# Performance work log

Hardware: AMD Instinct MI355X
Metric: run time of the kernel (lower is better)

Reference implementation:

```python
"""Hybrid decoder block (Hymba-style parallel head groups) over all positions.

Each layer:
  1. pre-RMSNorm -> ONE combined input projection whose columns are partitioned into
     [FoX q | FoX k | FoX v | FoX forget logits | RG-LRU input branch | RG-LRU gate branch]
     - head group A: forgetting attention (FoX), 8 heads x 128, QK-norm, logit bias
       c_t - c_s with c = cumsum(log sigmoid(forget logits)), causal, 128-query blocks
     - head group B: Griffin recurrent block, 1024 channels in 8 blocks of 128:
       width-4 causal depthwise conv -> RG-LRU (associative scan) -> * gelu(gate branch)
     per-group output RMSNorm (learned gains), concatenation, ONE output projection, residual add
  2. pre-RMSNorm -> cross-attention (4 heads x 128, QK-norm) into 256 memory tokens, residual add
  3. pre-RMSNorm -> dense SwiGLU FFN (hidden 5632), residual add

Inputs:  x (BATCH, SEQ, D_MODEL) f32, mem (BATCH, 256, D_MODEL) f32, per-layer parameters
         stacked along a leading DEPTH axis.
Output:  (BATCH, SEQ, D_MODEL)
"""
import math
import jax, jax.numpy as jnp
from jax import lax

D_MODEL = 2048
BATCH = 4
SEQ = 2048
DEPTH = 1

N_MEM = 256
HEAD_DIM = 128
FOX_HEADS = 8
FOX_W = FOX_HEADS * HEAD_DIM
LRU_W = D_MODEL - FOX_W
LRU_BLOCKS = 8
LRU_BLOCK = LRU_W // LRU_BLOCKS
LRU_C = 8.0
CONV_W = 4
MIX_W = FOX_W + LRU_W
IN_W = 3 * FOX_W + FOX_HEADS + 2 * LRU_W
XATT_HEADS = 4
XATT_W = XATT_HEADS * HEAD_DIM
FFN_HIDDEN = int(math.ceil((8 * D_MODEL / 3) / 256) * 256)
Q_BLOCK = 128
RMS_EPS = 1e-6

SPLITS = (FOX_W, 2 * FOX_W, 3 * FOX_W, 3 * FOX_W + FOX_HEADS, 3 * FOX_W + FOX_HEADS + LRU_W)


def rmsnorm(x, g):
    xf = x.astype(jnp.float32)
    y = xf * lax.rsqrt(jnp.mean(xf * xf, axis=-1, keepdims=True) + RMS_EPS)
    return (y * g.astype(jnp.float32)).astype(x.dtype)


def forgetting_attention(q, k, v, c):
    """q, k, v: (B, H, S, dh); c: (B, H, S) float32 cumulative log forget gates.
    logit[t, s] = q_t.k_s / sqrt(dh) + c_t - c_s for s <= t; swept over 128-query blocks."""
    B, H, S, dh = q.shape
    nb = S // Q_BLOCK
    scale = 1.0 / math.sqrt(dh)
    qb = q.reshape(B, H, nb, Q_BLOCK, dh).transpose(2, 0, 1, 3, 4)
    cb = c.reshape(B, H, nb, Q_BLOCK).transpose(2, 0, 1, 3)
    k_pos = jnp.arange(S)

    def one_block(args):
        q_i, c_i, i = args
        s = jnp.einsum('bhqd,bhkd->bhqk', q_i, k, preferred_element_type=jnp.float32) * scale
        s = s + c_i[..., None] - c[:, :, None, :]
        q_pos = i * Q_BLOCK + jnp.arange(Q_BLOCK)
        causal = k_pos[None, :] <= q_pos[:, None]
        s = jnp.where(causal, s, -jnp.inf)
        p = jax.nn.softmax(s, axis=-1)
        return jnp.einsum('bhqk,bhkd->bhqd', p.astype(v.dtype), v)

    o = lax.map(one_block, (qb, cb, jnp.arange(nb)))
    return o.transpose(1, 2, 0, 3, 4).reshape(B, H, S, dh)


def causal_depthwise_conv(u, w, b):
    """u: (B, S, C); w: (CONV_W, C), tap CONV_W-1 is the current position; b: (C,)."""
    S = u.shape[1]
    up = jnp.pad(u, ((0, 0), (CONV_W - 1, 0), (0, 0)))
    return b + sum(w[j] * up[:, j:j + S] for j in range(CONV_W))


def rg_lru(u, w_ra, b_ra, w_ri, b_ri, lam):
    """Real-gated linear recurrent unit. u: (B, S, LRU_W).
    r = sigmoid(blockdiag(W_a) u + b_a), i = sigmoid(blockdiag(W_x) u + b_x),
    log a = -LRU_C * r * softplus(-lam), h_t = a_t h_{t-1} + sqrt(1 - a_t^2) (i_t u_t)."""
    B, S, W = u.shape
    ub = u.reshape(B, S, LRU_BLOCKS, LRU_BLOCK)
    r = jax.nn.sigmoid(jnp.einsum('bsnc,ncd->bsnd', ub, w_ra).reshape(B, S, W) + b_ra)
    i = jax.nn.sigmoid(jnp.einsum('bsnc,ncd->bsnd', ub, w_ri).reshape(B, S, W) + b_ri)
    log_a = -LRU_C * r.astype(jnp.float32) * jax.nn.softplus(-lam.astype(jnp.float32))
    a = jnp.exp(log_a)
    b_in = jnp.sqrt(-jnp.expm1(2.0 * log_a)) * (i * u).astype(jnp.float32)

    def combine(left, right):
        a1, b1 = left
        a2, b2 = right
        return a1 * a2, a2 * b1 + b2

    _, h = lax.associative_scan(combine, (a, b_in), axis=1)
    return h.astype(u.dtype)


def setup_inputs(seed: int = 0) -> dict:
    key = jax.random.key(seed)
    ks = jax.random.split(key, 32)
    f32 = jnp.float32

    def nrm(k, shape, scale):
        return jax.random.normal(k, shape, f32) * scale

    def gain(k, shape):
        return 1.0 + 0.02 * jax.random.normal(k, shape, f32)

    L = DEPTH
    a_c = jax.random.uniform(ks[13], (L, LRU_W), f32, 0.9, 0.999)
    s_lam = a_c ** (1.0 / LRU_C)
    lam = jnp.log(s_lam) - jnp.log1p(-s_lam)
    return {
        "x": nrm(ks[0], (BATCH, SEQ, D_MODEL), 1.0),
        "mem": nrm(ks[1], (BATCH, N_MEM, D_MODEL), 1.0),
        "g_mix": gain(ks[2], (L, D_MODEL)),
        "w_in": nrm(ks[3], (L, D_MODEL, IN_W), D_MODEL ** -0.5),
        "b_f": jax.random.uniform(ks[4], (L, FOX_HEADS), f32, 3.0, 5.0),
        "g_q": gain(ks[5], (L, HEAD_DIM)),
        "g_k": gain(ks[6], (L, HEAD_DIM)),
        "conv_w": nrm(ks[7], (L, CONV_W, LRU_W), CONV_W ** -0.5),
        "conv_b": nrm(ks[8], (L, LRU_W), 0.02),
        "w_ra": nrm(ks[9], (L, LRU_BLOCKS, LRU_BLOCK, LRU_BLOCK), LRU_BLOCK ** -0.5),
        "b_ra": nrm(ks[10], (L, LRU_W), 0.02),
        "w_ri": nrm(ks[11], (L, LRU_BLOCKS, LRU_BLOCK, LRU_BLOCK), LRU_BLOCK ** -0.5),
        "b_ri": nrm(ks[12], (L, LRU_W), 0.02),
        "lam": lam,
        "g_fox_out": gain(ks[14], (L, FOX_W)),
        "g_lru_out": gain(ks[15], (L, LRU_W)),
        "w_out": nrm(ks[16], (L, MIX_W, D_MODEL), MIX_W ** -0.5),
        "g_xattn": gain(ks[17], (L, D_MODEL)),
        "g_mem": gain(ks[18], (L, D_MODEL)),
        "w_cq": nrm(ks[19], (L, D_MODEL, XATT_W), D_MODEL ** -0.5),
        "w_ckv": nrm(ks[20], (L, D_MODEL, 2 * XATT_W), D_MODEL ** -0.5),
        "g_cq": gain(ks[21], (L, HEAD_DIM)),
        "g_ck": gain(ks[22], (L, HEAD_DIM)),
        "w_co": nrm(ks[23], (L, XATT_W, D_MODEL), XATT_W ** -0.5),
        "g_ffn": gain(ks[24], (L, D_MODEL)),
        "w_gate_up": nrm(ks[25], (L, D_MODEL, 2 * FFN_HIDDEN), D_MODEL ** -0.5),
        "w_down": nrm(ks[26], (L, FFN_HIDDEN, D_MODEL), FFN_HIDDEN ** -0.5),
    }


def reference(x, mem, g_mix, w_in, b_f, g_q, g_k, conv_w, conv_b, w_ra, b_ra, w_ri, b_ri,
              lam, g_fox_out, g_lru_out, w_out, g_xattn, g_mem, w_cq, w_ckv, g_cq, g_ck,
              w_co, g_ffn, w_gate_up, w_down):
    B, S, _ = x.shape
    M = mem.shape[1]
    for l in range(DEPTH):
        h = rmsnorm(x, g_mix[l])
        proj = h @ w_in[l]
        q, k, v, f_logit, u, gate = jnp.split(proj, SPLITS, axis=-1)
        q = rmsnorm(q.reshape(B, S, FOX_HEADS, HEAD_DIM), g_q[l]).transpose(0, 2, 1, 3)
        k = rmsnorm(k.reshape(B, S, FOX_HEADS, HEAD_DIM), g_k[l]).transpose(0, 2, 1, 3)
        v = v.reshape(B, S, FOX_HEADS, HEAD_DIM).transpose(0, 2, 1, 3)
        log_f = jax.nn.log_sigmoid((f_logit + b_f[l]).astype(jnp.float32))
        c = lax.cumsum(log_f, axis=1).transpose(0, 2, 1)
        o_fox = forgetting_attention(q, k, v, c)
        o_fox = o_fox.transpose(0, 2, 1, 3).reshape(B, S, FOX_W)

        u = causal_depthwise_conv(u, conv_w[l], conv_b[l])
        y_lru = rg_lru(u, w_ra[l], b_ra[l], w_ri[l], b_ri[l], lam[l]) * jax.nn.gelu(gate)

        mix = jnp.concatenate([rmsnorm(o_fox, g_fox_out[l]), rmsnorm(y_lru, g_lru_out[l])], axis=-1)
        x = x + mix @ w_out[l]

        hq = rmsnorm(x, g_xattn[l])
        mn = rmsnorm(mem, g_mem[l])
        cq = rmsnorm((hq @ w_cq[l]).reshape(B, S, XATT_HEADS, HEAD_DIM), g_cq[l])
        ck, cv = jnp.split(mn @ w_ckv[l], 2, axis=-1)
        ck = rmsnorm(ck.reshape(B, M, XATT_HEADS, HEAD_DIM), g_ck[l])
        cv = cv.reshape(B, M, XATT_HEADS, HEAD_DIM)
        s = jnp.einsum('bshd,bmhd->bhsm', cq, ck, preferred_element_type=jnp.float32) / math.sqrt(HEAD_DIM)
        p = jax.nn.softmax(s, axis=-1)
        o_x = jnp.einsum('bhsm,bmhd->bshd', p.astype(cv.dtype), cv).reshape(B, S, XATT_W)
        x = x + o_x @ w_co[l]

        hf = rmsnorm(x, g_ffn[l])
        f_gate, f_up = jnp.split(hf @ w_gate_up[l], 2, axis=-1)
        x = x + (jax.nn.silu(f_gate) * f_up) @ w_down[l]
    return x
```

## Files before the change

kernel.hip:

```cpp
#include <hip/hip_runtime.h>
#include <hip/hip_bf16.h>
#include <hip/hip_cooperative_groups.h>
#include <cstdio>
#include <cstdint>
namespace cg = cooperative_groups;


template <int K> __device__ __forceinline__ float shx(float v) { static_assert(K < 32, "use sum32"); return __int_as_float(__builtin_amdgcn_ds_swizzle(__float_as_int(v), (K << 10) | 0x1f)); }
__device__ __forceinline__ float sum32(float v) { auto rr = __builtin_amdgcn_permlane32_swap(__float_as_uint(v), __float_as_uint(v), false, false); return __uint_as_float(rr[0]) + __uint_as_float(rr[1]); }
constexpr int WTAB_OFF = 147456 - 256, XBST_OFF = 147456 - 512;
__device__ __forceinline__ int hw_slot() { return (int)(__builtin_amdgcn_s_getreg((5 << 11) | 4) & 63u); }
__device__ __forceinline__ int my_tid() {
    const int slot = hw_slot();
    const int wave = __builtin_amdgcn_readfirstlane(*(volatile __attribute__((address_space(3))) int*)(unsigned)(WTAB_OFF + slot * 4));
    int l; asm volatile("v_mbcnt_lo_u32_b32 %0, -1, 0\n\tv_mbcnt_hi_u32_b32 %0, -1, %0" : "=v"(l));
    return wave * 64 + l;
}
namespace pg8 {
#define PG8_LAS __attribute__((address_space(3)))
typedef unsigned short bf16_t;
typedef short bf16x8 __attribute__((ext_vector_type(8)));
typedef float f32x4 __attribute__((ext_vector_type(4)));
typedef unsigned u32x4 __attribute__((ext_vector_type(4)));
constexpr int BM = 256, BK = 64, HALF = 128, HTB = HALF * BK * 2  , STAGE_BYTES = 8 * HTB, NXCD = 8, WGM = 8;
// ... 565 lines not shown
    for (int r = 0; r < 16; ++r) rli[r] = __builtin_amdgcn_rcpf(li_l[crow(r, hi)]);
    int r32e = r32, hie = hi; asm volatile("" : "+v"(r32e), "+v"(hie));
    char* Ob = (char*)cur.O; const unsigned ob0 = (unsigned)((wid * QBLK + 4 * hie) * ost + r32e) * 2u;
#pragma unroll
    for (int r = 0; r < 16; ++r) { const unsigned rowoff = ob0 + (unsigned)(((r & 3) + 8 * (r >> 2)) * ost * 2); float ss_ = 0.f;
#pragma unroll
        for (int d0 = 0; d0 < 4; ++d0) { const float v = o[d0][r] * rli[r]; ss_ += v * v;
            const float vn = shx<1>(v);
            if ((r32e & 1) == 0) *(unsigned*)(Ob + rowoff + d0 * 64) = cvtpk(v, vn); }
        if (HAS_SS) { ss_ += shx<1>(ss_); ss_ += shx<2>(ss_); ss_ += shx<4>(ss_); ss_ += shx<8>(ss_); ss_ += shx<16>(ss_);
            if (r32e == 0) *(float*)((char*)cur.SS + (unsigned)(wid * QBLK + 4 * hie + (r & 3) + 8 * (r >> 2)) * 32u) = ss_; }
        SBAR(); }
    if constexpr (F32) {
#pragma unroll
        for (int d0 = 0; d0 < 8; ++d0) S.qr[d0] = pack8(S.tq[2 * d0], S.tq[2 * d0 + 1]); }
    __syncthreads();
#undef RESC
#undef KBASE
#undef CBT
#undef ACT
#undef MASKT
#undef SEAM_K0
#undef HALF_STEP
}
#undef ROW
}

#define GAS __attribute__((address_space(1)))
#define LAS __attribute__((address_space(3)))
typedef unsigned short bf16;
typedef unsigned v4u __attribute__((ext_vector_type(4)));
typedef float f32x4 __attribute__((ext_vector_type(4)));
#define LDS_WAIT() asm volatile("s_waitcnt lgkmcnt(0)" ::: "memory")
#define VM_WAIT() asm volatile("s_waitcnt vmcnt(0)" ::: "memory")
__device__ __forceinline__ unsigned f2bf(float f) { unsigned u = __builtin_bit_cast(unsigned, f); return (u + 0x7fffu + ((u >> 16) & 1u)) >> 16; }
__device__ __forceinline__ unsigned pk2(float lo, float hi) { return f2bf(lo) | (f2bf(hi) << 16); }
__device__ __forceinline__ float bflo(unsigned w) { return __uint_as_float(w << 16); }
__device__ __forceinline__ float bfhi(unsigned w) { return __uint_as_float(w & 0xffff0000u); }

#ifndef LB2
#define LB2 2
#endif
#ifndef FOX_HAS_SS
#define FOX_HAS_SS false
#endif
#ifndef FOX_SS
#define FOX_SS (SSQF + ((size_t)b * SEQ + x * 256) * 8 + h)
#endif
#ifndef FOX_CB
#define FOX_CB CB_OFF
#endif
#ifndef USE_XB
#define USE_XB 1
#endif
#if USE_XB
#define GSYNC() xcd_barrier(xbar)
#else
#define GSYNC() grid.sync()
#endif
#ifndef REP
#define REP 0
#endif
#ifndef PH
#define PH 0x1ff
#endif
constexpr int NWAVES = 8, NTHR = 512;
constexpr int BATCH = 4, SEQ = 2048, DM = 2048, M = BATCH * SEQ, NMEM = 256, MMEM = BATCH * NMEM;
constexpr int FOXW = 1024, LRUW = 1024, INW = 5128, INWP = 5376, XW = 512, FFN = 5632;
constexpr float EPS = 1e-6f;
constexpr size_t MiB = 1u << 20;
constexpr size_t WS_WIN = 1 * MiB, WS_WOUT = 22 * MiB, WS_WCQ = 30 * MiB, WS_WCKV = 32 * MiB, WS_WCO = 36 * MiB, WS_WGU = 38 * MiB, WS_WDN = 82 * MiB, WS_WLRU = 104 * MiB;
constexpr size_t WS_XN = 105 * MiB, WS_MN = 137 * MiB, WS_Q = 141 * MiB, WS_K = 157 * MiB, WS_V = 173 * MiB, WS_U = 189 * MiB, WS_GG = 205 * MiB, WS_UC = 221 * MiB;
constexpr size_t WS_LF = 237 * MiB, WS_CK = 238 * MiB, WS_CV = 239 * MiB, WS_MIX = 240 * MiB, WS_SSQF = 272 * MiB, WS_SSQL = 273 * MiB, WS_X1 = 274 * MiB;
constexpr size_t WS_SSQ1 = 338 * MiB, WS_CQ = 339 * MiB, WS_SSQ2 = 347 * MiB, WS_END = 348 * MiB;
constexpr size_t WS_HL = WS_X1, WS_AC = WS_X1 + 16 * MiB, WS_ENDH = WS_SSQ2, WS_ENDA = WS_SSQ2 + 256 * 1024;
constexpr size_t WS_X1B = WS_XN  , WS_OX = WS_Q  , WS_X2B = WS_MIX  , WS_H = WS_Q  ;
constexpr int LDS_BYTES = 147456, RED_OFF = 131072, CB_OFF = 69632, WSUM_OFF = 77824;

__device__ __forceinline__ float wave_sum(float v) { v += shx<1>(v); v += shx<2>(v); v += shx<4>(v); v += shx<8>(v); v += shx<16>(v); return sum32(v); }
__device__ __forceinline__ void transpose_item(const float* W, int ldw, int k0, int srcn0, int nvalid, const float* ks, bf16* WT, int ldt, int drow0, LAS float* scr, int lane) {
    f32x4 v[8];
#pragma unroll
    for (int i = 0; i < 8; ++i) { const int kk = 8 * i + (lane >> 3), n4 = (lane & 7) * 4;
        v[i] = (n4 < nvalid) ? *(const GAS f32x4*)(W + (size_t)(k0 + kk) * ldw + srcn0 + n4) : (f32x4){0.f, 0.f, 0.f, 0.f}; }
#pragma unroll
    for (int i = 0; i < 8; ++i) { const int kk = 8 * i + (lane >> 3), n4 = (lane & 7) * 4; f32x4 x = v[i]; if (ks) x = x * ks[k0 + kk];
        LAS float* d = scr + kk * 33 + n4; d[0] = x.x; d[1] = x.y; d[2] = x.z; d[3] = x.w; }
    LDS_WAIT(); asm volatile("" ::: "memory");
    const int c = lane & 7;
#pragma unroll
    for (int j = 0; j < 4; ++j) { const int n = (lane >> 3) + 8 * j; const LAS float* s = scr + (8 * c) * 33 + n;
        v4u o; o.x = pk2(s[0 * 33], s[1 * 33]); o.y = pk2(s[2 * 33], s[3 * 33]); o.z = pk2(s[4 * 33], s[5 * 33]); o.w = pk2(s[6 * 33], s[7 * 33]);
        *(GAS v4u*)(WT + (size_t)(drow0 + n) * ldt + k0 + 8 * c) = o; }
    LDS_WAIT(); asm volatile("" ::: "memory");
}
__device__ __forceinline__ void rms_row_to_bf16(const float* xrow, const float* g, bf16* orow, int lane) {
    const GAS f32x4* xr = (const GAS f32x4*)xrow + lane; const GAS f32x4* gr = (const GAS f32x4*)g + lane;
    f32x4 v[8]; float s = 0.f;
#pragma unroll
    for (int j = 0; j < 8; ++j) { v[j] = xr[64 * j]; s += (v[j].x * v[j].x + v[j].y * v[j].y) + (v[j].z * v[j].z + v[j].w * v[j].w); }
    const float rstd = 1.0f / sqrtf(wave_sum(s) * (1.f / DM) + EPS);
    GAS unsigned long long* o8 = (GAS unsigned long long*)orow + lane;
#pragma unroll
    for (int j = 0; j < 8; ++j) { const f32x4 gg = gr[64 * j]; o8[64 * j] = (unsigned long long)pk2(v[j].x * rstd * gg.x, v[j].y * rstd * gg.y) | ((unsigned long long)pk2(v[j].z * rstd * gg.z, v[j].w * rstd * gg.w) << 32); }
}

#define XB_TMO      128
#define XB_XCNT(j)  (256  + 64 * (j))
#define XB_XSUB(j)  (1280 + 64 * (j))
#define XB_XGEN(j)  (2304 + 64 * (j))
#define XB_TOP      3328
#define XB_TOPGEN   3392
#define XCD_BAR_WORDS 3456
#define XB_SPIN_CAP (1u << 18)

__device__ __forceinline__ unsigned xb_ld(unsigned* p)              { return __hip_atomic_load(p, __ATOMIC_RELAXED, __HIP_MEMORY_SCOPE_AGENT); }
__device__ __forceinline__ unsigned xb_add(unsigned* p, unsigned v) { return __hip_atomic_fetch_add(p, v, __ATOMIC_RELAXED, __HIP_MEMORY_SCOPE_AGENT); }
__device__ __forceinline__ unsigned xb_xcc_id() { return (unsigned)__builtin_amdgcn_s_getreg((3 << 11) | 20) & 0xFu; }
#define XB_SPIN(cond, bar) do { unsigned _sp = 0; while (cond) { __builtin_amdgcn_s_sleep(1); \
    if ((++_sp & 255u) == 0u) { if (xb_ld(&(bar)[XB_TMO])) break; if (_sp > XB_SPIN_CAP) { atomicAdd(&(bar)[XB_TMO], 1u); break; } } } } while (0)

struct XcdBarrier {
    unsigned* bar; unsigned x;
    volatile LAS unsigned* st;
};

__device__ __forceinline__ XcdBarrier xcd_barrier_post(unsigned* bar, volatile LAS unsigned* st) {
    XcdBarrier b; b.bar = bar; b.x = xb_xcc_id(); b.st = st;
    if (my_tid() == 0) (void)xb_add(&bar[XB_XCNT(b.x)], 1u);
    return b;
}
__device__ __forceinline__ void xcd_barrier_complete(unsigned* bar, unsigned x, unsigned& nloc, unsigned& nx) {
    const unsigned G = gridDim.x * gridDim.y * gridDim.z;
    unsigned sum, cnt, mine, sp = 0u;
    for (;;) {
        sum = 0u; cnt = 0u; mine = 0u;
#pragma unroll
        for (unsigned j = 0; j < 16; ++j) { const unsigned c = xb_ld(&bar[XB_XCNT(j)]); sum += c; cnt += (c > 0u) ? 1u : 0u; mine = (j == x) ? c : mine; }
        if (sum == G) break;
        __builtin_amdgcn_s_sleep(1);
        if ((++sp & 255u) == 0u) { if (xb_ld(&bar[XB_TMO])) break; if (sp > XB_SPIN_CAP) { atomicAdd(&bar[XB_TMO], 1u); break; } }
    }
    nloc = mine > 0u ? mine : 1u; nx = cnt > 0u ? cnt : 1u;
}

__device__ __forceinline__ void xcd_barrier(const XcdBarrier& b) {
    asm volatile("s_waitcnt vmcnt(0)" ::: "memory");
    __syncthreads();
    if (my_tid() == 0) {
        unsigned* bar = b.bar;
        __builtin_amdgcn_s_waitcnt(0);
        unsigned nloc = b.st[0], nx = b.st[1];
        if (nloc == 0u) { xcd_barrier_complete(bar, b.x, nloc, nx); b.st[0] = nloc; b.st[1] = nx; }
        const unsigned old = xb_add(&bar[XB_XSUB(b.x)], 1u);
        const unsigned gen = old / nloc;
        if (old + 1u == (gen + 1u) * nloc) {
            __builtin_amdgcn_fence(__ATOMIC_RELEASE, "agent");
            asm volatile("s_waitcnt vmcnt(0)" ::: "memory");
            const unsigned og = xb_add(&bar[XB_TOP], 1u);
            const unsigned tg = og / nx;
            if (og + 1u == (tg + 1u) * nx) xb_add(&bar[XB_TOPGEN], 1u);
            else XB_SPIN(xb_ld(&bar[XB_TOPGEN]) == tg, bar);
            __builtin_amdgcn_fence(__ATOMIC_ACQUIRE, "agent");
            xb_add(&bar[XB_XGEN(b.x)], 1u);
            asm volatile("s_waitcnt vmcnt(0)" ::: "memory");
        } else {
            XB_SPIN(xb_ld(&bar[XB_XGEN(b.x)]) == gen, bar);
            __builtin_amdgcn_fence(__ATOMIC_ACQUIRE, "agent");
            asm volatile("s_waitcnt vmcnt(0)" ::: "memory");
        }
    }
    __syncthreads();
}

struct Args { const float* in[27]; float* out; unsigned char* ws; };
enum { I_X = 0, I_MEM, I_GMIX, I_WIN, I_BF, I_GQ, I_GK, I_CONVW, I_CONVB, I_WRA, I_BRA, I_WRI, I_BRI, I_LAM, I_GFOX, I_GLRU, I_WOUT, I_GXATTN, I_GMEM, I_WCQ, I_WCKV, I_GCQ, I_GCK, I_WCO, I_GFFN, I_WGU, I_WDN };

constexpr int KB_D = DM / 64;
constexpr int I0 = (INWP / 32) * KB_D, I3 = (2 * XW / 32) * KB_D, I7 = 16 * 4 * 2, N_EARLY = I0 + I3 + I7;
constexpr int I1 = (DM / 32) * KB_D, I2 = (XW / 32) * KB_D, I4 = (DM / 32) * (XW / 64), I5 = (2 * FFN / 32) * KB_D, I6 = (DM / 32) * (FFN / 64), N_LATE = I1 + I2 + I4 + I5 + I6;
constexpr int N_LATE_P1 = I1 + I2 + I4 + 2560;
constexpr int N_LATE_P2 = N_LATE_P1 + 2440;
__device__ __forceinline__ void early_item(const Args& a, int r, LAS float* scr, int lane) {
    unsigned char* ws = a.ws;
    if (r < I0) { const int rg = r / KB_D, kb = r % KB_D, d = rg * 32; int src = d, nv = 32;
        if (d >= 3072 && d < 5120) src = d + 8; else if (d == 5120) { src = 3072; nv = 8; } else if (d > 5120) { src = 0; nv = 0; }
        transpose_item(a.in[I_WIN], INW, kb * 64, src, nv, nullptr, (bf16*)(ws + WS_WIN), DM, d, scr, lane); return; } r -= I0;
    if (r < I3) { const int rg = r / KB_D, kb = r % KB_D;
        transpose_item(a.in[I_WCKV], 2 * XW, kb * 64, rg * 32, 32, nullptr, (bf16*)(ws + WS_WCKV), DM, rg * 32, scr, lane); return; } r -= I3;
    { const int mtx = r >> 3, sub = r & 7, rg = sub >> 1, kb = sub & 1, n = mtx >> 1, which = mtx & 1;
        transpose_item((which ? a.in[I_WRI] : a.in[I_WRA]) + (size_t)n * 128 * 128, 128, kb * 64, rg * 32, 32, nullptr, (bf16*)(ws + WS_WLRU) + (size_t)(n * 256 + which * 128) * 128, 128, rg * 32, scr, lane); }
}
__device__ __forceinline__ void late_item(const Args& a, int r, LAS float* scr, int lane) {
    unsigned char* ws = a.ws;
    if (r < I1) { const int rg = r / KB_D, kb = r % KB_D; const float* ks = kb < 16 ? a.in[I_GFOX] : a.in[I_GLRU] - 1024;
        transpose_item(a.in[I_WOUT], DM, kb * 64, rg * 32, 32, ks, (bf16*)(ws + WS_WOUT), DM, rg * 32, scr, lane); return; } r -= I1;
    if (r < I2) { const int rg = r / KB_D, kb = r % KB_D;
        transpose_item(a.in[I_WCQ], XW, kb * 64, rg * 32, 32, a.in[I_GXATTN], (bf16*)(ws + WS_WCQ), DM, rg * 32, scr, lane); return; } r -= I2;
    if (r < I4) { const int rg = r / (XW / 64), kb = r % (XW / 64);
        transpose_item(a.in[I_WCO], DM, kb * 64, rg * 32, 32, nullptr, (bf16*)(ws + WS_WCO), XW, rg * 32, scr, lane); return; } r -= I4;
    if (r < I5) { const int rg = r / KB_D, kb = r % KB_D, d = rg * 32, tile = d >> 8, w = d & 255; const int src = w < 128 ? tile * 128 + w : FFN + tile * 128 + (w - 128);
        transpose_item(a.in[I_WGU], 2 * FFN, kb * 64, src, 32, a.in[I_GFFN], (bf16*)(ws + WS_WGU), DM, d, scr, lane); return; } r -= I5;
    { const int rg = r / (FFN / 64), kb = r % (FFN / 64);
        transpose_item(a.in[I_WDN], DM, kb * 64, rg * 32, 32, nullptr, (bf16*)(ws + WS_WDN), FFN, rg * 32, scr, lane); }
}
__device__ __forceinline__ void late_range(const Args& a, LAS unsigned char* lds, int lo, int hi, int w, int nw, int wave, int lane) {
    LAS float* scr = (LAS float*)(lds + wave * 16384);
    for (int it = lo + w; it < hi; it += nw) late_item(a, it, scr, lane);
}
__device__ __forceinline__ void p0_prologue(const Args& a, LAS unsigned char* lds, int wave, int lane, int G) {
    unsigned char* ws = a.ws;
    LAS float* scr = (LAS float*)(lds + wave * 16384);
    const int gw = blockIdx.x * NWAVES + wave, NGW = G * NWAVES;
    for (int it = gw; it < N_EARLY; it += NGW) early_item(a, it, scr, lane);
    if (G != 256) for (int it = gw; it < N_LATE; it += NGW) late_item(a, it, scr, lane);
    for (int m = gw; m < M + MMEM; m += NGW) {
        if (m < M) rms_row_to_bf16(a.in[I_X] + (size_t)m * DM, a.in[I_GMIX], (bf16*)(ws + WS_XN) + (size_t)m * DM, lane);
        else rms_row_to_bf16(a.in[I_MEM] + (size_t)(m - M) * DM, a.in[I_GMEM], (bf16*)(ws + WS_MN) + (size_t)(m - M) * DM, lane);
    }
}

__device__ __forceinline__ void conv_chunk(const bf16* U, bf16* UC, const float* cw, const float* cbias, int row0, int s0, int nblk, int tid) {
    asm volatile("" : "+v"(tid));
    const int c8 = nblk * 128 + (tid & 15) * 8;
    f32x4 w[4][2], bb[2];
#pragma unroll
    for (int j = 0; j < 4; ++j) { w[j][0] = *(const f32x4*)(cw + j * LRUW + c8); w[j][1] = *(const f32x4*)(cw + j * LRUW + c8 + 4); }
    bb[0] = *(const f32x4*)(cbias + c8); bb[1] = *(const f32x4*)(cbias + c8 + 4);
#pragma unroll 2
    for (int p = 0; p < 8; ++p) { const int rl = p * 32 + (tid >> 4), s = s0 + rl; const unsigned grow = (unsigned)(row0 + rl);
        f32x4 a0 = bb[0], a1 = bb[1];
#pragma unroll
        for (int j = 0; j < 4; ++j) { if (s - 3 + j >= 0) { const v4u uw = *(const v4u*)((const char*)U + ((grow - 3 + j) * LRUW + c8) * 2u);
            a0 += w[j][0] * (f32x4){bflo(uw.x), bfhi(uw.x), bflo(uw.y), bfhi(uw.y)}; a1 += w[j][1] * (f32x4){bflo(uw.z), bfhi(uw.z), bflo(uw.w), bfhi(uw.w)}; } }
        v4u o; o.x = pk2(a0.x, a0.y); o.y = pk2(a0.z, a0.w); o.z = pk2(a1.x, a1.y); o.w = pk2(a1.z, a1.w);
        *(v4u*)((char*)UC + (grow * LRUW + c8) * 2u) = o; }
}

__global__ void __launch_bounds__(NTHR, LB2) hymba_fwd(Args a) {
    extern __shared__ __attribute__((aligned(16))) unsigned char lds_raw[];
    cg::grid_group grid = cg::this_grid();
    LAS unsigned char* lds = (LAS unsigned char*)lds_raw;
    { const int t0 = threadIdx.x; if ((t0 & 63) == 0) *(volatile LAS int*)(lds + WTAB_OFF + hw_slot() * 4) = t0 >> 6;
      if (t0 < 2) *(volatile LAS unsigned*)(lds + XBST_OFF + t0 * 4) = 0u; }
    __syncthreads();
    const XcdBarrier xbar = xcd_barrier_post((unsigned*)a.ws, (volatile LAS unsigned*)(lds + XBST_OFF));
    const int G = gridDim.x, c = blockIdx.x;
#define WIN ((bf16*)(a.ws + WS_WIN))
#define WOUT ((bf16*)(a.ws + WS_WOUT))
#define WCQ ((bf16*)(a.ws + WS_WCQ))
#define WCKV ((bf16*)(a.ws + WS_WCKV))
#define WCO ((bf16*)(a.ws + WS_WCO))
#define WGU ((bf16*)(a.ws + WS_WGU))
#define WDN ((bf16*)(a.ws + WS_WDN))
#define WLRU ((bf16*)(a.ws + WS_WLRU))
#define XN ((bf16*)(a.ws + WS_XN))
#define MN ((bf16*)(a.ws + WS_MN))
#define Qh ((bf16*)(a.ws + WS_Q))
#define Kh ((bf16*)(a.ws + WS_K))
#define Vh ((bf16*)(a.ws + WS_V))
#define U ((bf16*)(a.ws + WS_U))
#define GG ((bf16*)(a.ws + WS_GG))
#define UC ((bf16*)(a.ws + WS_UC))
#define LF ((float*)(a.ws + WS_LF))
#define CK ((bf16*)(a.ws + WS_CK))
#define CV ((bf16*)(a.ws + WS_CV))
#define MIX ((bf16*)(a.ws + WS_MIX))
#define SSQF ((float*)(a.ws + WS_SSQF))
#define SSQL ((float*)(a.ws + WS_SSQL))
#define X1 ((float*)(a.ws + WS_X1))
#define X1B ((bf16*)(a.ws + WS_X1B))
#define SSQ1 ((float*)(a.ws + WS_SSQ1))
#define CQ ((bf16*)(a.ws + WS_CQ))
#define OX ((bf16*)(a.ws + WS_OX))
#define X2B ((bf16*)(a.ws + WS_X2B))
#define SSQ2 ((float*)(a.ws + WS_SSQ2))
#define H ((bf16*)(a.ws + WS_H))
#define HL ((bf16*)(a.ws + WS_HL))
#define AC ((bf16*)(a.ws + WS_AC))
#define ENDH ((float*)(a.ws + WS_ENDH))
#define ENDA ((float*)(a.ws + WS_ENDA))
#define red ((PG8_LAS float*)(lds + RED_OFF))

    for (int rep = 0; rep < 1 + ((REP >> 0) & 1); ++rep) {
    if (PH & 1) { int tid = my_tid(); p0_prologue(a, lds, __builtin_amdgcn_readfirstlane(tid >> 6), tid & 63, G); }
    GSYNC();
    if (a.ws == nullptr) grid.sync();
    }

    for (int rep = 0; rep < 1 + ((REP >> 1) & 1); ++rep) {
    if (PH & 2) {
        pg8::Gemm g{XN, WIN, M, INWP, DM, DM, DM}; pg8::StaticOrder S; S.init(M, INWP, G, c);
        pg8::EpiIn E{0, Qh, Kh, Vh, U, GG, LF, a.in[I_GQ], a.in[I_GK], a.in[I_BF], red};
        pg8::gemm_phase<pg8::EpiIn, pg8::StaticOrder, true, true>(lds, g, S, E);
        pg8::Gemm g2{MN, WCKV, MMEM, 2 * XW, DM, DM, DM}; pg8::StaticOrder S2; S2.init(MMEM, 2 * XW, G, (c + 16) % G);
        pg8::EpiCkv E2{0, CK, CV, a.in[I_GCK], red};
        pg8::gemm_phase<pg8::EpiCkv, pg8::StaticOrder, true, true>(lds, g2, S2, E2);
        if (G == 256 && c >= 160 && c < 240) { const int t2 = my_tid(); late_range(a, lds, 0, N_LATE_P1, (c - 160) * NWAVES + (t2 >> 6), 80 * NWAVES, __builtin_amdgcn_readfirstlane(t2 >> 6), t2 & 63); }
    }
    GSYNC();
    }

    for (int rep = 0; rep < 1 + ((REP >> 2) & 1); ++rep) {
    if (PH & 4) { int cF = c, tid = my_tid(); asm volatile("" : "+s"(cF)); const int lane = tid & 63, wave = __builtin_amdgcn_readfirstlane(tid >> 6);
      for (int L = cF; L < 256; L += G) {
        {
#if !defined(NO_FOX)
            const int bh = L >> 3, x = L & 7, b = bh >> 3, h = bh & 7;
            const int tid = my_tid();
            LAS float* cbl = (LAS float*)(lds + CB_OFF); LAS float* wsum = (LAS float*)(lds + WSUM_OFF);
            { const float* lf = LF + ((size_t)b * SEQ + tid * 4) * 8 + h;
              const float v0 = lf[0], v1 = lf[8], v2 = lf[16], v3 = lf[24]; const float t0 = v0, t1 = t0 + v1, t2 = t1 + v2, t3 = t2 + v3;
              wsum[tid] = t3; __syncthreads();
              for (int o = 1; o < 512; o <<= 1) { const float v = wsum[tid] + (tid >= o ? wsum[tid - o] : 0.f); __syncthreads(); wsum[tid] = v; __syncthreads(); }
              const float off = wsum[tid] - t3;
              const float ns = -1.0f / att::SCALE;
              *(LAS f32x4*)(cbl + tid * 4) = (f32x4){(off + t0) * ns, (off + t1) * ns, (off + t2) * ns, (off + t3) * ns};
              __syncthreads(); }
            typedef att::BlockRef<att::bf16, att::bf16> BR;
            BR cur, nxt;
            { const size_t hrow = (size_t)bh * SEQ;
              cur.Q = (const att::bf16*)Qh + (hrow + x * 256) * 128; cur.K = (const att::bf16*)Kh + hrow * 128; cur.V = (const att::bf16*)Vh + hrow * 128;
              cur.O = (att::bf16*)MIX + ((size_t)b * SEQ + x * 256) * 2048 + h * 128; cur.SS = FOX_SS; cur.P0 = x * 256;
              nxt = cur; }
            att::Seam<att::bf16> S;
            att::causal_swa_prime<att::bf16, att::bf16>(cur, 1 << 20, (char*)lds_raw, S);
            att::causal_swa_block<att::bf16, att::bf16, 2048, FOX_HAS_SS>(cur, nxt, SEQ, 1 << 20, (char*)lds_raw, S, FOX_CB);
            VM_WAIT(); __syncthreads(); __builtin_amdgcn_fence(__ATOMIC_ACQUIRE, "agent");
            const int tq = my_tid();
            for (int p = 0; p < 8; ++p) { const int qb = x, rl = p * 32 + (tq >> 4); const size_t trow = (size_t)b * SEQ + qb * 256 + rl;
                const v4u w = *(const v4u*)(MIX + trow * 2048 + h * 128 + (tq & 15) * 8);
                float ss = (bflo(w.x) * bflo(w.x) + bfhi(w.x) * bfhi(w.x)) + (bflo(w.y) * bflo(w.y) + bfhi(w.y) * bfhi(w.y)) + (bflo(w.z) * bflo(w.z) + bfhi(w.z) * bfhi(w.z)) + (bflo(w.w) * bflo(w.w) + bfhi(w.w) * bfhi(w.w));
                ss += shx<1>(ss); ss += shx<2>(ss); ss += shx<4>(ss); ss += shx<8>(ss);
                if ((tq & 15) == 0) SSQF[trow * 8 + h] = ss; }
            VM_WAIT(); __syncthreads();
#endif
        }
    } }
    if (PH & 4) { int cL = c, tid = my_tid(); asm volatile("" : "+s"(cL));
      const bool fast = (G == 256); const int xw = cL & 7;
      const int k0 = xw == 0 ? 0 : xw == 1 ? 3 : xw == 2 ? 5 : xw == 3 ? 7 : 8, k1 = xw == 0 ? 3 : xw == 1 ? 5 : xw == 2 ? 7 : 8;
      const int lfirst = fast ? (cL >> 3) * 8 + k0 : cL, lend = fast ? (cL >> 3) * 8 + k1 : 256, lstep = fast ? 1 : G;
      const bool in_lru = !fast || xw <= 3; const unsigned need = fast ? 128u : (unsigned)G;
      for (int L = lfirst; L < lend; L += lstep) {
            const int pm = L >> 3, nblk = L & 7, row0 = pm * 256;
            conv_chunk(U, UC, a.in[I_CONVW], a.in[I_CONVB], row0, (pm & 7) * 256, nblk, tid);
            VM_WAIT(); __syncthreads(); __builtin_amdgcn_fence(__ATOMIC_ACQUIRE, "agent");
            pg8::Gemm g{UC + (size_t)row0 * LRUW + nblk * 128, WLRU + (size_t)nblk * 256 * 128, 256, 256, 128, LRUW, 128}; pg8::OneUnit S;
            pg8::EpiLru E{0, UC, HL, AC, ENDH + pm * 1024, ENDA + pm * 1024, a.in[I_BRA], a.in[I_BRI], a.in[I_LAM], row0, nblk};
            pg8::gemm_phase<pg8::EpiLru, pg8::OneUnit, false, true>(lds, g, S, E);
      }
      if (in_lru) {
        VM_WAIT(); __syncthreads();
        if (my_tid() == 0) { unsigned* cnt = (unsigned*)(a.ws + 15360);
            __builtin_amdgcn_fence(__ATOMIC_RELEASE, "agent"); asm volatile("s_waitcnt vmcnt(0)" ::: "memory");
            (void)__hip_atomic_fetch_add(cnt, 1u, __ATOMIC_RELAXED, __HIP_MEMORY_SCOPE_AGENT);
            unsigned sp = 0; while (__hip_atomic_load(cnt, __ATOMIC_RELAXED, __HIP_MEMORY_SCOPE_AGENT) < need && ++sp < (1u << 22)) __builtin_amdgcn_s_sleep(1);
            __builtin_amdgcn_fence(__ATOMIC_ACQUIRE, "agent"); asm volatile("s_waitcnt vmcnt(0)" ::: "memory"); }
        __syncthreads();
    { int tid = my_tid();
      for (int L = lfirst; L < lend; L += lstep) { const int pm = L >> 3, nblk = L & 7, j = pm & 7, c8 = nblk * 128 + (tid & 15) * 8;
        f32x4 hi0 = {0.f, 0.f, 0.f, 0.f}, hi1 = {0.f, 0.f, 0.f, 0.f};
        for (int i = 0; i < j; ++i) { const float* eh = ENDH + (pm - j + i) * 1024 + c8; const float* ea = ENDA + (pm - j + i) * 1024 + c8;
            hi0 = *(const f32x4*)ea * hi0 + *(const f32x4*)eh; hi1 = *(const f32x4*)(ea + 4) * hi1 + *(const f32x4*)(eh + 4); }
#pragma unroll 2
        for (int p = 0; p < 8; ++p) { const unsigned row = (unsigned)(pm * 256 + p * 32 + (tid >> 4)), o = (row * 1024u + c8) * 2u;
            const v4u hw = *(const v4u*)((const char*)HL + o), aw = *(const v4u*)((const char*)AC + o), gw = *(const v4u*)((const char*)GG + o);
            const f32x4 y0 = ((f32x4){bflo(hw.x), bfhi(hw.x), bflo(hw.y), bfhi(hw.y)} + (f32x4){bflo(aw.x), bfhi(aw.x), bflo(aw.y), bfhi(aw.y)} * hi0) * (f32x4){bflo(gw.x), bfhi(gw.x), bflo(gw.y), bfhi(gw.y)};
            const f32x4 y1 = ((f32x4){bflo(hw.z), bfhi(hw.z), bflo(hw.w), bfhi(hw.w)} + (f32x4){bflo(aw.z), bfhi(aw.z), bflo(aw.w), bfhi(aw.w)} * hi1) * (f32x4){bflo(gw.z), bfhi(gw.z), bflo(gw.w), bfhi(gw.w)};
            float ss = (y0.x * y0.x + y0.y * y0.y) + (y0.z * y0.z + y0.w * y0.w) + (y1.x * y1.x + y1.y * y1.y) + (y1.z * y1.z + y1.w * y1.w);
            v4u ow; ow.x = pk2(y0.x, y0.y); ow.y = pk2(y0.z, y0.w); ow.z = pk2(y1.x, y1.y); ow.w = pk2(y1.z, y1.w);
            *(v4u*)((char*)MIX + ((size_t)row * 2048 + 1024 + c8) * 2) = ow;
            ss += shx<1>(ss); ss += shx<2>(ss); ss += shx<4>(ss); ss += shx<8>(ss);
            if ((tid & 15) == 0) SSQL[row * 8 + nblk] = ss; } } }
      }
      if (!fast || xw == 4 || xw == 5) { const int t2 = my_tid(); const int wi = fast ? ((cL >> 3) * 2 + (xw - 4)) : cL, nwi = fast ? 64 : G;
        late_range(a, lds, N_LATE_P1, N_LATE_P2, wi * NWAVES + (t2 >> 6), nwi * NWAVES, __builtin_amdgcn_readfirstlane(t2 >> 6), t2 & 63); } }
    GSYNC();
    }

    for (int rep = 0; rep < 1 + ((REP >> 3) & 1); ++rep) {
    if (PH & 8) {
        pg8::Gemm g{MIX, WOUT, M, DM, DM, DM, DM}; pg8::StaticOrder S; S.init(M, DM, G, c);
        pg8::EpiRes<true> E{16, a.in[I_X], nullptr, nullptr, X1B, SSQ1, SSQF, SSQL};
        pg8::gemm_phase<pg8::EpiRes<true>, pg8::StaticOrder, true, true>(lds, g, S, E);
    }
    GSYNC();
    }

    for (int rep = 0; rep < 1 + ((REP >> 4) & 1); ++rep) {
    if (PH & 16) {
        pg8::Gemm g{X1B, WCQ, M, XW, DM, DM, DM}; pg8::StaticOrder S; S.init(M, XW, G, c);
        pg8::EpiCq E{0, CQ, a.in[I_GCQ], SSQ1, red};
        pg8::gemm_phase<pg8::EpiCq, pg8::StaticOrder, true, true>(lds, g, S, E);
        if (G == 256 && c >= 64) { const int t2 = my_tid(); late_range(a, lds, N_LATE_P2, N_LATE, (c - 64) * NWAVES + (t2 >> 6), 192 * NWAVES, __builtin_amdgcn_readfirstlane(t2 >> 6), t2 & 63); }
    }
    GSYNC();
    }

    for (int rep = 0; rep < 1 + ((REP >> 5) & 1); ++rep) {
    if (PH & 32) for (int L = c; L < 128; L += G) {
        const int bh = L >> 3, qb = L & 7, b = bh >> 2, h = bh & 3;
        att::BlockRef<att::bf16, att::bf16> r;
        r.Q = (const att::bf16*)CQ + ((size_t)bh * SEQ + qb * 256) * 128; r.K = (const att::bf16*)CK + (size_t)bh * NMEM * 128; r.V = (const att::bf16*)CV + (size_t)bh * NMEM * 128;
        r.O = (att::bf16*)OX + ((size_t)b * SEQ + qb * 256) * XW + h * 128; r.SS = nullptr; r.P0 = 1 << 16;
        att::Seam<att::bf16> S;
        att::causal_swa_prime<att::bf16, att::bf16>(r, 1 << 20, (char*)lds_raw, S);
        att::causal_swa_block<att::bf16, att::bf16, XW, false>(r, r, NMEM, 1 << 20, (char*)lds_raw, S, -1);
        VM_WAIT(); __syncthreads();
    }
    GSYNC();
    }

    for (int rep = 0; rep < 1 + ((REP >> 6) & 1); ++rep) {
    if (PH & 64) {
        pg8::Gemm g{OX, WCO, M, DM, XW, XW, XW}; pg8::StaticOrder S; S.init(M, DM, G, c);
        pg8::EpiRes<false> E{0, nullptr, X1B, nullptr, X2B, SSQ2, nullptr, nullptr};
        pg8::gemm_phase<pg8::EpiRes<false>, pg8::StaticOrder, true, true>(lds, g, S, E);
    }
    GSYNC();
    }

    for (int rep = 0; rep < 1 + ((REP >> 7) & 1); ++rep) {
    if (PH & 128) {
        pg8::Gemm g{X2B, WGU, M, 2 * FFN, DM, DM, DM}; pg8::StaticOrder S; S.init(M, 2 * FFN, G, c);
        pg8::EpiGu E{0, H, SSQ2, red};
        pg8::gemm_phase<pg8::EpiGu, pg8::StaticOrder, true, true>(lds, g, S, E);
    }
    GSYNC();
    }

    if (PH & 256) {
        pg8::Gemm g{H, WDN, M, DM, FFN, FFN, FFN}; pg8::StaticOrder S; S.init(M, DM, G, c);
        pg8::EpiRes<false> E{0, nullptr, X2B, a.out, nullptr, nullptr, nullptr, nullptr};
        pg8::gemm_phase<pg8::EpiRes<false>, pg8::StaticOrder, true, true>(lds, g, S, E);
    }
}

#undef WIN
#undef WOUT
#undef WCQ
#undef WCKV
#undef WCO
#undef WGU
#undef WDN
#undef WLRU
#undef XN
#undef MN
#undef Qh
#undef Kh
#undef Vh
#undef U
#undef GG
#undef UC
#undef LF
#undef CK
#undef CV
#undef MIX
#undef SSQF
#undef SSQL
#undef X1
#undef X1B
#undef SSQ1
#undef CQ
#undef OX
#undef X2B
#undef SSQ2
#undef H
#undef HL
#undef AC
#undef ENDH
#undef ENDA
#undef red
extern "C" void kernel_launch(void* const* d_in, const int* in_sizes, int n_in, void* d_out, int out_size, void* d_ws, size_t ws_size, hipStream_t stream) {
    static int grid = 0;
    if (grid == 0) {
        if (n_in != 27 || in_sizes[0] != M * DM || out_size != M * DM || ws_size < WS_END) { fprintf(stderr, "kernel_launch: unexpected shapes (n_in %d, in0 %d, out %d, ws %zu)\n", n_in, n_in > 0 ? in_sizes[0] : -1, out_size, ws_size); grid = -1; return; }
        int dev = 0, cus = 0, per_cu = 0;
        (void)hipGetDevice(&dev); (void)hipDeviceGetAttribute(&cus, hipDeviceAttributeMultiprocessorCount, dev);
        if (hipFuncSetAttribute((const void*)hymba_fwd, hipFuncAttributeMaxDynamicSharedMemorySize, LDS_BYTES) != hipSuccess) { fprintf(stderr, "kernel_launch: hipFuncSetAttribute failed\n"); grid = -1; return; }
        if (hipOccupancyMaxActiveBlocksPerMultiprocessor(&per_cu, (const void*)hymba_fwd, NTHR, LDS_BYTES) != hipSuccess || per_cu < 1) { fprintf(stderr, "kernel_launch: occupancy query says %d\n", per_cu); per_cu = 1; }
        (void)hipGetLastError();
        grid = cus * per_cu;
    }
    if (grid < 0) return;
    Args a{};
    for (int i = 0; i < 27; ++i) a.in[i] = (const float*)d_in[i];
    a.out = (float*)d_out; a.ws = (unsigned char*)d_ws;
    if (hipMemsetAsync(d_ws, 0, 16384, stream) != hipSuccess) { fprintf(stderr, "kernel_launch: memset of the barrier words failed\n"); return; }
    void* args[] = {&a};
    hipError_t e = hipLaunchCooperativeKernel((const void*)hymba_fwd, dim3(grid), dim3(NTHR), args, LDS_BYTES, stream);
    if (e != hipSuccess) fprintf(stderr, "cooperative launch failed: %s (grid %d)\n", hipGetErrorString(e), grid);
}
```

Measured before the change: 1.252 ms.

## Split FoX and RG-LRU across disjoint workgroup halves with paired causal blocks

Phase 4 now runs on disjoint halves of the persistent grid. Workgroups 0-127 each take two FoX query blocks paired as x and 7-x, which balances the causal triangle work. Workgroups 128-255 run the LRU conv/GEMM chunks, the cross-chunk scan and the late work. Before, every workgroup did a FoX block and then its LRU share. The change aims to fix load imbalance and let attention overlap with the recurrent branch, at the cost of a separate GSYNC path for non-256 grids and a changed head/block mapping.

Result: faster. 1.134 ms (-9.4%).

```diff
diff --git a/kernel.hip b/kernel.hip
--- a/kernel.hip
+++ b/kernel.hip
@@ -891,12 +891,50 @@
     }
 
     for (int rep = 0; rep < 1 + ((REP >> 2) & 1); ++rep) {
+    if (PH & 4) { int cL = c, tid = my_tid(); asm volatile("" : "+s"(cL));
+      const int nl = G > 128 ? G - 128 : G;
+      if (G <= 128 || cL >= 128)
+      for (int L = (G > 128 ? cL - 128 : cL); L < 256; L += nl) {
+            const int pm = L >> 3, nblk = L & 7, row0 = pm * 256;
+            conv_chunk(U, UC, a.in[I_CONVW], a.in[I_CONVB], row0, (pm & 7) * 256, nblk, tid);
+            VM_WAIT(); __syncthreads(); __builtin_amdgcn_fence(__ATOMIC_ACQUIRE, "agent");
+            pg8::Gemm g{UC + (size_t)row0 * LRUW + nblk * 128, WLRU + (size_t)nblk * 256 * 128, 256, 256, 128, LRUW, 128}; pg8::OneUnit S;
+            pg8::EpiLru E{0, UC, HL, AC, ENDH + pm * 1024, ENDA + pm * 1024, a.in[I_BRA], a.in[I_BRI], a.in[I_LAM], row0, nblk};
+            pg8::gemm_phase<pg8::EpiLru, pg8::OneUnit, false, true>(lds, g, S, E);
+      }
+      if (G == 256 && cL >= 128) {
+        VM_WAIT(); __syncthreads();
+        if (my_tid() == 0) { unsigned* cnt = (unsigned*)(a.ws + 15360);
+            __builtin_amdgcn_fence(__ATOMIC_RELEASE, "agent"); asm volatile("s_waitcnt vmcnt(0)" ::: "memory");
+            (void)__hip_atomic_fetch_add(cnt, 1u, __ATOMIC_RELAXED, __HIP_MEMORY_SCOPE_AGENT);
+            unsigned sp = 0; while (__hip_atomic_load(cnt, __ATOMIC_RELAXED, __HIP_MEMORY_SCOPE_AGENT) < 128u && ++sp < (1u << 22)) __builtin_amdgcn_s_sleep(1);
+            __builtin_amdgcn_fence(__ATOMIC_ACQUIRE, "agent"); asm volatile("s_waitcnt vmcnt(0)" ::: "memory"); }
+        __syncthreads();
+#define P2B_FIRST (cL - 128)
+#define P2B_STRIDE 128
+    { int tid = my_tid();
+      for (int L = P2B_FIRST; L < 256; L += P2B_STRIDE) { const int pm = L >> 3, nblk = L & 7, j = pm & 7, c8 = nblk * 128 + (tid & 15) * 8;
+        f32x4 hi0 = {0.f, 0.f, 0.f, 0.f}, hi1 = {0.f, 0.f, 0.f, 0.f};
+        for (int i = 0; i < j; ++i) { const float* eh = ENDH + (pm - j + i) * 1024 + c8; const float* ea = ENDA + (pm - j + i) * 1024 + c8;
+            hi0 = *(const f32x4*)ea * hi0 + *(const f32x4*)eh; hi1 = *(const f32x4*)(ea + 4) * hi1 + *(const f32x4*)(eh + 4); }
+#pragma unroll 2
+        for (int p = 0; p < 8; ++p) { const unsigned row = (unsigned)(pm * 256 + p * 32 + (tid >> 4)), o = (row * 1024u + c8) * 2u;
+            const v4u hw = *(const v4u*)((const char*)HL + o), aw = *(const v4u*)((const char*)AC + o), gw = *(const v4u*)((const char*)GG + o);
+            const f32x4 y0 = ((f32x4){bflo(hw.x), bfhi(hw.x), bflo(hw.y), bfhi(hw.y)} + (f32x4){bflo(aw.x), bfhi(aw.x), bflo(aw.y), bfhi(aw.y)} * hi0) * (f32x4){bflo(gw.x), bfhi(gw.x), bflo(gw.y), bfhi(gw.y)};
+            const f32x4 y1 = ((f32x4){bflo(hw.z), bfhi(hw.z), bflo(hw.w), bfhi(hw.w)} + (f32x4){bflo(aw.z), bfhi(aw.z), bflo(aw.w), bfhi(aw.w)} * hi1) * (f32x4){bflo(gw.z), bfhi(gw.z), bflo(gw.w), bfhi(gw.w)};
+            float ss = (y0.x * y0.x + y0.y * y0.y) + (y0.z * y0.z + y0.w * y0.w) + (y1.x * y1.x + y1.y * y1.y) + (y1.z * y1.z + y1.w * y1.w);
+            v4u ow; ow.x = pk2(y0.x, y0.y); ow.y = pk2(y0.z, y0.w); ow.z = pk2(y1.x, y1.y); ow.w = pk2(y1.z, y1.w);
+            *(v4u*)((char*)MIX + ((size_t)row * 2048 + 1024 + c8) * 2) = ow;
+            ss += shx<1>(ss); ss += shx<2>(ss); ss += shx<4>(ss); ss += shx<8>(ss);
+            if ((tid & 15) == 0) SSQL[row * 8 + nblk] = ss; } } }
+#undef P2B_FIRST
+#undef P2B_STRIDE
+        { const int t2 = my_tid(); late_range(a, lds, N_LATE_P1, N_LATE_P2, (cL - 128) * NWAVES + (t2 >> 6), 128 * NWAVES, __builtin_amdgcn_readfirstlane(t2 >> 6), t2 & 63); } } }
     if (PH & 4) { int cF = c, tid = my_tid(); asm volatile("" : "+s"(cF)); const int lane = tid & 63, wave = __builtin_amdgcn_readfirstlane(tid >> 6);
-      for (int L = cF; L < 256; L += G) {
+      for (int L = cF; L < 128; L += G) {
         {
 #if !defined(NO_FOX)
-            const int bh = L >> 3, x = L & 7, b = bh >> 3, h = bh & 7;
-            const int tid = my_tid();
+            const int bh = (L & 7) * 4 + ((L >> 3) >> 2), x = (L >> 3) & 3, b = bh >> 3, h = bh & 7;
             LAS float* cbl = (LAS float*)(lds + CB_OFF); LAS float* wsum = (LAS float*)(lds + WSUM_OFF);
             { const float* lf = LF + ((size_t)b * SEQ + tid * 4) * 8 + h;
               const float v0 = lf[0], v1 = lf[8], v2 = lf[16], v3 = lf[24]; const float t0 = v0, t1 = t0 + v1, t2 = t1 + v2, t3 = t2 + v3;
@@ -911,44 +949,31 @@
             { const size_t hrow = (size_t)bh * SEQ;
               cur.Q = (const att::bf16*)Qh + (hrow + x * 256) * 128; cur.K = (const att::bf16*)Kh + hrow * 128; cur.V = (const att::bf16*)Vh + hrow * 128;
               cur.O = (att::bf16*)MIX + ((size_t)b * SEQ + x * 256) * 2048 + h * 128; cur.SS = FOX_SS; cur.P0 = x * 256;
-              nxt = cur; }
+              nxt = cur; const int d = (7 - 2 * x) * 256;
+              nxt.Q += (size_t)d * 128; nxt.O += (size_t)d * 2048; nxt.SS += (size_t)d * 8; nxt.P0 += d; }
             att::Seam<att::bf16> S;
             att::causal_swa_prime<att::bf16, att::bf16>(cur, 1 << 20, (char*)lds_raw, S);
-            att::causal_swa_block<att::bf16, att::bf16, 2048, FOX_HAS_SS>(cur, nxt, SEQ, 1 << 20, (char*)lds_raw, S, FOX_CB);
+            for (int p = 0; p < 2; ++p) {
+                att::causal_swa_block<att::bf16, att::bf16, 2048, FOX_HAS_SS>(cur, nxt, SEQ, 1 << 20, (char*)lds_raw, S, FOX_CB);
+                cur = nxt; }
             VM_WAIT(); __syncthreads(); __builtin_amdgcn_fence(__ATOMIC_ACQUIRE, "agent");
-            const int tq = my_tid();
-            for (int p = 0; p < 8; ++p) { const int qb = x, rl = p * 32 + (tq >> 4); const size_t trow = (size_t)b * SEQ + qb * 256 + rl;
-                const v4u w = *(const v4u*)(MIX + trow * 2048 + h * 128 + (tq & 15) * 8);
+            for (int p = 0; p < 16; ++p) { const int qb = (p < 8) ? x : 7 - x, rl = (p & 7) * 32 + (tid >> 4); const size_t trow = (size_t)b * SEQ + qb * 256 + rl;
+                const v4u w = *(const v4u*)(MIX + trow * 2048 + h * 128 + (tid & 15) * 8);
                 float ss = (bflo(w.x) * bflo(w.x) + bfhi(w.x) * bfhi(w.x)) + (bflo(w.y) * bflo(w.y) + bfhi(w.y) * bfhi(w.y)) + (bflo(w.z) * bflo(w.z) + bfhi(w.z) * bfhi(w.z)) + (bflo(w.w) * bflo(w.w) + bfhi(w.w) * bfhi(w.w));
                 ss += shx<1>(ss); ss += shx<2>(ss); ss += shx<4>(ss); ss += shx<8>(ss);
-                if ((tq & 15) == 0) SSQF[trow * 8 + h] = ss; }
+                if ((tid & 15) == 0) SSQF[trow * 8 + h] = ss; }
             VM_WAIT(); __syncthreads();
 #endif
         }
     } }
-    if (PH & 4) { int cL = c, tid = my_tid(); asm volatile("" : "+s"(cL));
-      const bool fast = (G == 256); const int xw = cL & 7;
-      const int k0 = xw == 0 ? 0 : xw == 1 ? 3 : xw == 2 ? 5 : xw == 3 ? 7 : 8, k1 = xw == 0 ? 3 : xw == 1 ? 5 : xw == 2 ? 7 : 8;
-      const int lfirst = fast ? (cL >> 3) * 8 + k0 : cL, lend = fast ? (cL >> 3) * 8 + k1 : 256, lstep = fast ? 1 : G;
-      const bool in_lru = !fast || xw <= 3; const unsigned need = fast ? 128u : (unsigned)G;
-      for (int L = lfirst; L < lend; L += lstep) {
-            const int pm = L >> 3, nblk = L & 7, row0 = pm * 256;
-            conv_chunk(U, UC, a.in[I_CONVW], a.in[I_CONVB], row0, (pm & 7) * 256, nblk, tid);
-            VM_WAIT(); __syncthreads(); __builtin_amdgcn_fence(__ATOMIC_ACQUIRE, "agent");
-            pg8::Gemm g{UC + (size_t)row0 * LRUW + nblk * 128, WLRU + (size_t)nblk * 256 * 128, 256, 256, 128, LRUW, 128}; pg8::OneUnit S;
-            pg8::EpiLru E{0, UC, HL, AC, ENDH + pm * 1024, ENDA + pm * 1024, a.in[I_BRA], a.in[I_BRI], a.in[I_LAM], row0, nblk};
-            pg8::gemm_phase<pg8::EpiLru, pg8::OneUnit, false, true>(lds, g, S, E);
-      }
-      if (in_lru) {
-        VM_WAIT(); __syncthreads();
-        if (my_tid() == 0) { unsigned* cnt = (unsigned*)(a.ws + 15360);
-            __builtin_amdgcn_fence(__ATOMIC_RELEASE, "agent"); asm volatile("s_waitcnt vmcnt(0)" ::: "memory");
-            (void)__hip_atomic_fetch_add(cnt, 1u, __ATOMIC_RELAXED, __HIP_MEMORY_SCOPE_AGENT);
-            unsigned sp = 0; while (__hip_atomic_load(cnt, __ATOMIC_RELAXED, __HIP_MEMORY_SCOPE_AGENT) < need && ++sp < (1u << 22)) __builtin_amdgcn_s_sleep(1);
-            __builtin_amdgcn_fence(__ATOMIC_ACQUIRE, "agent"); asm volatile("s_waitcnt vmcnt(0)" ::: "memory"); }
-        __syncthreads();
+    GSYNC();
+    }
+
+    if (G != 256) {
+#define P2B_FIRST c
+#define P2B_STRIDE G
     { int tid = my_tid();
-      for (int L = lfirst; L < lend; L += lstep) { const int pm = L >> 3, nblk = L & 7, j = pm & 7, c8 = nblk * 128 + (tid & 15) * 8;
+      for (int L = P2B_FIRST; L < 256; L += P2B_STRIDE) { const int pm = L >> 3, nblk = L & 7, j = pm & 7, c8 = nblk * 128 + (tid & 15) * 8;
         f32x4 hi0 = {0.f, 0.f, 0.f, 0.f}, hi1 = {0.f, 0.f, 0.f, 0.f};
         for (int i = 0; i < j; ++i) { const float* eh = ENDH + (pm - j + i) * 1024 + c8; const float* ea = ENDA + (pm - j + i) * 1024 + c8;
             hi0 = *(const f32x4*)ea * hi0 + *(const f32x4*)eh; hi1 = *(const f32x4*)(ea + 4) * hi1 + *(const f32x4*)(eh + 4); }
@@ -962,11 +987,9 @@
             *(v4u*)((char*)MIX + ((size_t)row * 2048 + 1024 + c8) * 2) = ow;
             ss += shx<1>(ss); ss += shx<2>(ss); ss += shx<4>(ss); ss += shx<8>(ss);
             if ((tid & 15) == 0) SSQL[row * 8 + nblk] = ss; } } }
-      }
-      if (!fast || xw == 4 || xw == 5) { const int t2 = my_tid(); const int wi = fast ? ((cL >> 3) * 2 + (xw - 4)) : cL, nwi = fast ? 64 : G;
-        late_range(a, lds, N_LATE_P1, N_LATE_P2, wi * NWAVES + (t2 >> 6), nwi * NWAVES, __builtin_amdgcn_readfirstlane(t2 >> 6), t2 & 63); } }
-    GSYNC();
-    }
+#undef P2B_FIRST
+#undef P2B_STRIDE
+    GSYNC(); }
 
     for (int rep = 0; rep < 1 + ((REP >> 3) & 1); ++rep) {
     if (PH & 8) {
```
